# Kernel optimization log

Measured on AMD Instinct MI355X. Metric: run time of the kernel, lower is better.

Reference implementation:

```python
import jax, jax.numpy as jnp
from jax import lax
import numpy as np

D_MODEL = 2048
BATCH = 4
SEQ = 8192
DEPTH = 4
DEC_BATCH = 8
DEC_SEQ = 32
PAST_LEN = 1024

CHUNK = 64
CONV_DIM = D_MODEL // 4
CONV_WIDTH = 3
ATT_HEAD_DIM = 128
ATT_DIM = D_MODEL // 2
ATT_HEADS = ATT_DIM // ATT_HEAD_DIM
BAND_CHUNKS = 8
BAND_PAST = BAND_CHUNKS * CHUNK
BAND_LEN = BAND_PAST + CHUNK
MAX_REL = 128
ML_HEAD_DIM = 128
ML_DIM = D_MODEL // 4
ML_HEADS = ML_DIM // ML_HEAD_DIM
D_FF = 4 * D_MODEL
EPS = 1e-6
NEG_INF = -1e30
IN_SPLITS = (CONV_DIM, CONV_DIM, CONV_DIM, ATT_DIM, ATT_DIM, ATT_DIM, ML_DIM, ML_DIM, ML_DIM, ML_DIM, ML_HEADS, ML_HEADS)
IN_DIM = sum(IN_SPLITS)


def rmsnorm(x, g):
    xf = x.astype(jnp.float32)
    y = xf * lax.rsqrt(jnp.mean(xf * xf, axis=-1, keepdims=True) + EPS)
    return (y * g.astype(jnp.float32)).astype(x.dtype)


def split_proj(proj):
    idx = [int(i) for i in np.cumsum(IN_SPLITS)[:-1]]
    return jnp.split(proj, idx, axis=-1)


def short_conv(xa, gate_b, gate_c, conv_w, buf):
    u = gate_c * xa
    u_ext = jnp.concatenate([buf.astype(u.dtype), u], axis=1)
    L = u.shape[1]
    y = sum(conv_w[j] * u_ext[:, j:j + L] for j in range(CONV_WIDTH))
    return gate_b * y, u_ext[:, -(CONV_WIDTH - 1):]


def band_attention(q, k, v, q_pos, k_pos, k_valid, rel_bias):
    s = jnp.einsum('bqhd,bkhd->bhqk', q, k).astype(jnp.float32) * (ATT_HEAD_DIM ** -0.5)
    rel = jnp.clip(q_pos[:, None] - k_pos[None, :], -MAX_REL, MAX_REL) + MAX_REL
    s = s + rel_bias.astype(jnp.float32)[:, rel][None]
    s = jnp.where(k_valid[None, None, None, :], s, NEG_INF)
    p = jax.nn.softmax(s, axis=-1)
    return jnp.einsum('bhqk,bkhd->bqhd', p.astype(v.dtype), v)


def prompt_attention(q, k, v, rel_bias):
    B, L = q.shape[0], q.shape[1]
    nc = L // CHUNK
    pad = ((0, 0), (BAND_PAST, 0), (0, 0), (0, 0))
    kp = jnp.pad(k, pad)
    vp = jnp.pad(v, pad)

    def one_chunk(c):
        start = c * CHUNK
        qc = lax.dynamic_slice_in_dim(q, start, CHUNK, axis=1)
        kb = lax.dynamic_slice_in_dim(kp, start, BAND_LEN, axis=1)
        vb = lax.dynamic_slice_in_dim(vp, start, BAND_LEN, axis=1)
        q_pos = start + jnp.arange(CHUNK)
        k_pos = start - BAND_PAST + jnp.arange(BAND_LEN)
        return band_attention(qc, kb, vb, q_pos, k_pos, k_pos >= 0, rel_bias)

    out = lax.map(one_chunk, jnp.arange(nc))
    return out.transpose(1, 0, 2, 3, 4).reshape(B, L, ATT_HEADS, ATT_HEAD_DIM)


def mlstm_chunk(state, q, k, v, log_i, log_f):
    c0, n0, m0 = state
    L = q.shape[2]
    b = jnp.cumsum(log_f, axis=-1)
    causal = jnp.tril(jnp.ones((L, L), dtype=bool))
    d = jnp.where(causal, b[..., :, None] - b[..., None, :] + log_i[..., None, :], -jnp.inf)
    inter = b + m0[..., None]
    m = jnp.maximum(inter, jnp.max(d, axis=-1))
    w_intra = jnp.exp(d - m[..., None])
    w_inter = jnp.exp(inter - m)
    s = jnp.einsum('bhtd,bhsd->bhts', q, k) * w_intra
    num = w_inter[..., None] * jnp.einsum('bhtd,bhde->bhte', q, c0) + jnp.einsum('bhts,bhse->bhte', s, v)
    den = w_inter * jnp.einsum('bhtd,bhd->bht', q, n0) + jnp.sum(s, axis=-1)
    h = num / jnp.maximum(jnp.abs(den), jnp.exp(-m))[..., None]
    b_last = b[..., -1]
    g = b_last[..., None] - b + log_i
    m_new = jnp.maximum(b_last + m0, jnp.max(g, axis=-1))
    w_state = jnp.exp(g - m_new[..., None])
    decay = jnp.exp(b_last + m0 - m_new)
    kw = k * w_state[..., None]
    c_new = decay[..., None, None] * c0 + jnp.einsum('bhsd,bhse->bhde', kw, v)
    n_new = decay[..., None] * n0 + jnp.sum(kw, axis=2)
    return (c_new, n_new, m_new), h


def mlstm_prompt(q, k, v, li, lf):
    B, L = q.shape[0], q.shape[1]
    nc = L // CHUNK

    def to_chunks4(a):
        return a.reshape(B, nc, CHUNK, ML_HEADS, ML_HEAD_DIM).transpose(1, 0, 3, 2, 4)

    def to_chunks3(a):
        return a.reshape(B, nc, CHUNK, ML_HEADS).transpose(1, 0, 3, 2)

    init = (jnp.zeros((B, ML_HEADS, ML_HEAD_DIM, ML_HEAD_DIM), jnp.float32),
            jnp.zeros((B, ML_HEADS, ML_HEAD_DIM), jnp.float32),
            jnp.zeros((B, ML_HEADS), jnp.float32))

    def step(carry, xs):
        return mlstm_chunk(carry, *xs)

    xs = (to_chunks4(q), to_chunks4(k), to_chunks4(v), to_chunks3(li), to_chunks3(lf))
    final, h = lax.scan(step, init, xs)
    h = h.transpose(1, 0, 3, 2, 4).reshape(B, L, ML_HEADS, ML_HEAD_DIM)
    return h, final


def mlstm_sample(q, k, v, li, lf, state):
    st = tuple(a.astype(jnp.float32) for a in state)
    new_state, h = mlstm_chunk(st, q.transpose(0, 2, 1, 3), k.transpose(0, 2, 1, 3), v.transpose(0, 2, 1, 3),
                               li.transpose(0, 2, 1), lf.transpose(0, 2, 1))
    return h.transpose(0, 2, 1, 3), new_state


def trunk_layer(x, conv_buf, past_k, past_v, ml_state, norm_mix_g, w_in, conv_w, q_norm_g, k_norm_g, rel_bias,
                b_igate, b_fgate, mlstm_norm_g, w_out, norm_mlp_g, w_up, w_down):
    B, L, _ = x.shape
    h = rmsnorm(x, norm_mix_g)
    xa, gb, gc, q, k, v, mq, mk, mv, mo, ig, fg = split_proj(h @ w_in)
    ya, conv_new = short_conv(xa, gb, gc, conv_w, conv_buf)
    q = rmsnorm(q.reshape(B, L, ATT_HEADS, ATT_HEAD_DIM), q_norm_g)
    k = rmsnorm(k.reshape(B, L, ATT_HEADS, ATT_HEAD_DIM), k_norm_g)
    v = v.reshape(B, L, ATT_HEADS, ATT_HEAD_DIM)
    if past_k is None:
        att = prompt_attention(q, k, v, rel_bias)
        keep = min(BAND_PAST, L)
        k_rows, v_rows = k[:, L - keep:], v[:, L - keep:]
    else:
        lc = past_k.shape[1]
        kb = jnp.concatenate([past_k.astype(k.dtype), k], axis=1)
        vb = jnp.concatenate([past_v.astype(v.dtype), v], axis=1)
        k_pos = jnp.arange(-lc, L)
        att = band_attention(q, kb, vb, jnp.arange(L), k_pos, jnp.ones((lc + L,), dtype=bool), rel_bias)
        k_rows, v_rows = k, v
    mq = mq.reshape(B, L, ML_HEADS, ML_HEAD_DIM).astype(jnp.float32)
    mk = mk.reshape(B, L, ML_HEADS, ML_HEAD_DIM).astype(jnp.float32) * (ML_HEAD_DIM ** -0.5)
    mv = mv.reshape(B, L, ML_HEADS, ML_HEAD_DIM).astype(jnp.float32)
    li = (ig + b_igate).astype(jnp.float32)
    lf = jax.nn.log_sigmoid((fg + b_fgate).astype(jnp.float32))
    if ml_state is None:
        h_ml, ml_new = mlstm_prompt(mq, mk, mv, li, lf)
    else:
        h_ml, ml_new = mlstm_sample(mq, mk, mv, li, lf, ml_state)
    yc = rmsnorm(h_ml, mlstm_norm_g.reshape(ML_HEADS, ML_HEAD_DIM)).astype(x.dtype)
    yc = yc * jax.nn.sigmoid(mo).reshape(B, L, ML_HEADS, ML_HEAD_DIM)
    mixed = jnp.concatenate([ya, att.reshape(B, L, ATT_DIM), yc.reshape(B, L, ML_DIM)], axis=-1)
    x = x + mixed @ w_out
    h2 = rmsnorm(x, norm_mlp_g)
    x = x + jnp.square(jax.nn.relu(h2 @ w_up)) @ w_down
    return x, conv_new, k_rows, v_rows, ml_new


def setup_inputs(seed: int = 0) -> dict:
    key = jax.random.key(seed)
    ks = jax.random.split(key, 24)

    def nrm(k, shape, scale):
        return jax.random.normal(k, shape, jnp.float32) * scale

    att_rows = min(BAND_PAST, PAST_LEN)
    return {
        "x_prompt": nrm(ks[0], (BATCH, SEQ, D_MODEL), 1.0),
        "x_sample": nrm(ks[1], (DEC_BATCH, DEC_SEQ, D_MODEL), 1.0),
        "cache_att_k": nrm(ks[2], (DEPTH, DEC_BATCH, att_rows, ATT_HEADS, ATT_HEAD_DIM), 1.0),
        "cache_att_v": nrm(ks[3], (DEPTH, DEC_BATCH, att_rows, ATT_HEADS, ATT_HEAD_DIM), 1.0),
        "state_conv": nrm(ks[4], (DEPTH, DEC_BATCH, CONV_WIDTH - 1, CONV_DIM), 1.0),
        "state_mlstm_c": nrm(ks[5], (DEPTH, DEC_BATCH, ML_HEADS, ML_HEAD_DIM, ML_HEAD_DIM), 0.5),
        "state_mlstm_n": nrm(ks[6], (DEPTH, DEC_BATCH, ML_HEADS, ML_HEAD_DIM), 0.5),
        "state_mlstm_m": nrm(ks[7], (DEPTH, DEC_BATCH, ML_HEADS), 1.0),
        "norm_mix_g": 1.0 + nrm(ks[8], (DEPTH, D_MODEL), 0.05),
        "w_in": nrm(ks[9], (DEPTH, D_MODEL, IN_DIM), D_MODEL ** -0.5),
        "conv_w": nrm(ks[10], (DEPTH, CONV_WIDTH, CONV_DIM), CONV_WIDTH ** -0.5),
        "q_norm_g": 1.0 + nrm(ks[11], (DEPTH, ATT_HEAD_DIM), 0.05),
        "k_norm_g": 1.0 + nrm(ks[12], (DEPTH, ATT_HEAD_DIM), 0.05),
        "rel_bias": nrm(ks[13], (DEPTH, ATT_HEADS, 2 * MAX_REL + 1), 0.2),
        "b_igate": nrm(ks[14], (DEPTH, ML_HEADS), 0.1),
        "b_fgate": jnp.linspace(3.0, 6.0, ML_HEADS, dtype=jnp.float32)[None, :] + nrm(ks[15], (DEPTH, ML_HEADS), 0.1),
        "mlstm_norm_g": 1.0 + nrm(ks[16], (DEPTH, ML_DIM), 0.05),
        "w_out": nrm(ks[17], (DEPTH, D_MODEL, D_MODEL), D_MODEL ** -0.5),
        "norm_mlp_g": 1.0 + nrm(ks[18], (DEPTH, D_MODEL), 0.05),
        "w_up": nrm(ks[19], (DEPTH, D_MODEL, D_FF), D_MODEL ** -0.5),
        "w_down": nrm(ks[20], (DEPTH, D_FF, D_MODEL), D_FF ** -0.5),
    }


def reference(x_prompt, x_sample, cache_att_k, cache_att_v, state_conv, state_mlstm_c, state_mlstm_n, state_mlstm_m,
              norm_mix_g, w_in, conv_w, q_norm_g, k_norm_g, rel_bias, b_igate, b_fgate, mlstm_norm_g, w_out,
              norm_mlp_g, w_up, w_down):
    yp, ys = x_prompt, x_sample
    pc, pk, pv, pcc, pn, pm = [], [], [], [], [], []
    sc, sk, sv, scc, sn, sm = [], [], [], [], [], []
    for l in range(DEPTH):
        params = (norm_mix_g[l], w_in[l], conv_w[l], q_norm_g[l], k_norm_g[l], rel_bias[l], b_igate[l], b_fgate[l],
                  mlstm_norm_g[l], w_out[l], norm_mlp_g[l], w_up[l], w_down[l])
        zero_buf = jnp.zeros((yp.shape[0], CONV_WIDTH - 1, CONV_DIM), yp.dtype)
        yp, cb, kr, vr, (c_, n_, m_) = trunk_layer(yp, zero_buf, None, None, None, *params)
        pc.append(cb); pk.append(kr); pv.append(vr); pcc.append(c_); pn.append(n_); pm.append(m_)
        ys, cb, kr, vr, (c_, n_, m_) = trunk_layer(ys, state_conv[l], cache_att_k[l], cache_att_v[l],
                                                   (state_mlstm_c[l], state_mlstm_n[l], state_mlstm_m[l]), *params)
        sc.append(cb); sk.append(kr); sv.append(vr); scc.append(c_); sn.append(n_); sm.append(m_)
    p_conv, p_k, p_v = jnp.stack(pc), jnp.stack(pk), jnp.stack(pv)
    p_c, p_n, p_m = jnp.stack(pcc), jnp.stack(pn), jnp.stack(pm)
    s_conv, s_k, s_v = jnp.stack(sc), jnp.stack(sk), jnp.stack(sv)
    s_c, s_n, s_m = jnp.stack(scc), jnp.stack(sn), jnp.stack(sm)
    return (yp, ys, p_conv, p_k, p_v, p_c, p_n, p_m, s_conv, s_k, s_v, s_c, s_n, s_m)
```

## Files before the change

kernel.hip:

```cpp
#include <hip/hip_runtime.h>
#include <cstdio>
#include <cstdint>

#ifndef MK_PER_PHASE
#define MK_PER_PHASE 0
#endif

#ifndef PH_EN
#define PH_EN 0x3ff
#endif
#ifndef PE_EN
#define PE_EN 0xf
#endif
#ifndef WGM_B
#define WGM_B 4
#endif
#ifndef WGM_F
#define WGM_F 4
#endif
#ifndef WGM_H
#define WGM_H 4
#endif
#ifndef WGM_I
#define WGM_I 4
// ... 437 lines not shown
        if (old + 1u == (gen + 1u) * nloc) {
            __builtin_amdgcn_fence(__ATOMIC_RELEASE, "agent");
            asm volatile("s_waitcnt vmcnt(0)" ::: "memory");
            const unsigned og = xb_add(&bar[XB_TOP], 1u);
            const unsigned tg = og / nx;
            if (og + 1u == (tg + 1u) * nx) xb_add(&bar[XB_TOPGEN], 1u);
            else XB_SPIN(xb_ld(&bar[XB_TOPGEN]) == tg, bar);
            __builtin_amdgcn_fence(__ATOMIC_ACQUIRE, "agent");
            xb_add(&bar[XB_XGEN(b.x)], 1u);
            asm volatile("s_waitcnt vmcnt(0)" ::: "memory");
        } else {
            XB_SPIN(xb_ld(&bar[XB_XGEN(b.x)]) == gen, bar);
            __builtin_amdgcn_fence(__ATOMIC_ACQUIRE, "agent");
            asm volatile("s_waitcnt vmcnt(0)" ::: "memory");
        }
    }
    __syncthreads();
}

#define KSWZ(row, colB) ((row) * 256 + ((colB) ^ (((row) & 7) << 4)))
__device__ __forceinline__ int crow(int r, int hi) { return (r & 3) + 8 * (r >> 2) + 4 * hi; }
__device__ __forceinline__ int v_st(int k, int c) { const int kk = (k & ~0xC) | ((k & 4) << 1) | ((k & 8) >> 1); return ((kk >> 3) * 4 + (c >> 5)) * 512 + ((kk & 7) * 32 + (c & 31)) * 2; }
__device__ __forceinline__ int v_rd_base(int lane) { return ((lane & 3) << 3) | (((lane >> 2) & 3) << 6) | (((lane >> 4) & 1) << 5) | (((lane >> 5) & 1) << 8); }
constexpr int v_rd_off(int d0, int ks, int half) { return d0 * 512 + ks * 4096 + half * 2048; }
template <int OFF> __device__ __forceinline__ s16x4 tr_read(int vb) {
    s16x4 r; asm volatile("ds_read_b64_tr_b16 %0, %1 offset:%2" : "=&v"(r) : "v"(vb), "i"(OFF) : "memory"); return r;
}
#define PKLH(L, H) (bf16x8){L[0], L[1], L[2], L[3], H[0], H[1], H[2], H[3]}
template <int D0> __device__ __forceinline__ void pv_one(f32x16& od, int vb, bf16x8 pa0, bf16x8 pa1, bf16x8 pa2, bf16x8 pa3) {
    const s16x4 l0 = tr_read<v_rd_off(D0, 0, 0)>(vb), h0 = tr_read<v_rd_off(D0, 0, 1)>(vb), l1 = tr_read<v_rd_off(D0, 1, 0)>(vb), h1 = tr_read<v_rd_off(D0, 1, 1)>(vb);
    const s16x4 l2 = tr_read<v_rd_off(D0, 2, 0)>(vb), h2 = tr_read<v_rd_off(D0, 2, 1)>(vb), l3 = tr_read<v_rd_off(D0, 3, 0)>(vb), h3 = tr_read<v_rd_off(D0, 3, 1)>(vb);
    asm volatile("s_waitcnt lgkmcnt(0)" ::: "memory"); SBAR();
    od = __builtin_amdgcn_mfma_f32_32x32x16_bf16(pa0, PKLH(l0, h0), od, 0, 0, 0);
    od = __builtin_amdgcn_mfma_f32_32x32x16_bf16(pa1, PKLH(l1, h1), od, 0, 0, 0);
    od = __builtin_amdgcn_mfma_f32_32x32x16_bf16(pa2, PKLH(l2, h2), od, 0, 0, 0);
    od = __builtin_amdgcn_mfma_f32_32x32x16_bf16(pa3, PKLH(l3, h3), od, 0, 0, 0);
}
__device__ __forceinline__ void pv_d0(f32x16* o, int vb, bf16x8 pa0, bf16x8 pa1, bf16x8 pa2, bf16x8 pa3) {
    pv_one<0>(o[0], vb, pa0, pa1, pa2, pa3); pv_one<1>(o[1], vb, pa0, pa1, pa2, pa3); pv_one<2>(o[2], vb, pa0, pa1, pa2, pa3); pv_one<3>(o[3], vb, pa0, pa1, pa2, pa3);
}
template <int D0, int KS> __device__ __forceinline__ bf16x8 tr_frag(int vb) {
    const s16x4 l = tr_read<v_rd_off(D0, KS, 0)>(vb), h = tr_read<v_rd_off(D0, KS, 1)>(vb);
    return PKLH(l, h);
}
__device__ __forceinline__ void qkt(f32x16& p0, f32x16& p1, int Ks  , const bf16x8* qr, int r32, int hi) {
    p0 = f32x16{}; p1 = f32x16{};
#pragma unroll
    for (int d0 = 0; d0 < 8; ++d0) { const int cb = (d0 * 16 + hi * 8) * 2;
        const bf16x8 b0 = *(const LAS bf16x8*)(uintptr_t)(unsigned)(Ks + KSWZ(r32, cb));
        const bf16x8 b1 = *(const LAS bf16x8*)(uintptr_t)(unsigned)(Ks + KSWZ(32 + r32, cb));
        p0 = __builtin_amdgcn_mfma_f32_32x32x16_bf16(b0, qr[d0], p0, 0, 0, 0);
        p1 = __builtin_amdgcn_mfma_f32_32x32x16_bf16(b1, qr[d0], p1, 0, 0, 0); }
}
#define PK4(P, BASE, OUT) do { unsigned a0 = cvtpk(P[BASE + 0], P[BASE + 1]), a1 = cvtpk(P[BASE + 2], P[BASE + 3]);   \
    unsigned b0 = cvtpk(P[BASE + 4], P[BASE + 5]), b1 = cvtpk(P[BASE + 6], P[BASE + 7]);                              \
    auto r0 = __builtin_amdgcn_permlane32_swap(a0, b0, false, false); auto r1 = __builtin_amdgcn_permlane32_swap(a1, b1, false, false); \
    u32x4 w = {r0[0], r1[0], r0[1], r1[1]}; OUT = *reinterpret_cast<bf16x8*>(&w); } while (0)
__device__ __forceinline__ float half_swap_add(float v) { auto rr = __builtin_amdgcn_permlane32_swap(__float_as_uint(v), __float_as_uint(v), false, false); return __uint_as_float(rr[0]) + __uint_as_float(rr[1]); }
__device__ __forceinline__ float half_swap_max(float v) { auto rr = __builtin_amdgcn_permlane32_swap(__float_as_uint(v), __float_as_uint(v), false, false); return fmaxf(__uint_as_float(rr[0]), __uint_as_float(rr[1])); }

struct Args {
    const float* x_prompt; const float* x_sample; const float* cache_k; const float* cache_v; const float* state_conv; const float* state_c; const float* state_n; const float* state_m;
    const float* norm_mix_g; const float* w_in; const float* conv_w; const float* q_norm_g; const float* k_norm_g; const float* rel_bias; const float* b_igate; const float* b_fgate;
    const float* mlstm_norm_g; const float* w_out; const float* norm_mlp_g; const float* w_up; const float* w_down;
    float* out; unsigned char* ws; int ph_lo, ph_hi, rep, pad;
};
struct Ctx {
    LAS unsigned char* lds; int tid, lane, wave, G, vcu;
};
constexpr int NPH_LAYER = 9, NPHASES = DEPTH * NPH_LAYER;
__device__ __forceinline__ int hw_tid(int wave) { int ln; asm volatile("v_mbcnt_lo_u32_b32 %0, -1, 0\n\tv_mbcnt_hi_u32_b32 %0, -1, %0" : "=v"(ln)); return wave * 64 + ln; }
__device__ __forceinline__ Ctx relaunder(const Ctx& c) { Ctx d = c; const int t = hw_tid(c.wave); d.tid = t; d.lane = t & 63; return d; }

__device__ __forceinline__ void transpose_item(const float* W, int K, int ldn, int nblk, bf16* WT, LAS float* scr, int item, int lane, const float* gain = nullptr) {
    const int kb = item / nblk, nb = item % nblk, k0 = 64 * kb, n0 = 32 * nb;
    const int c = lane & 7;
    f32x4 g0 = (f32x4){1.f, 1.f, 1.f, 1.f}, g1 = g0;
    if (gain) { g0 = *(const f32x4*)(gain + k0 + 8 * c); g1 = *(const f32x4*)(gain + k0 + 8 * c + 4); }
#pragma unroll 8
    for (int i = 0; i < 32; ++i) { const int kk = 2 * i + (lane >> 5); scr[kk * 33 + (lane & 31)] = W[(size_t)(k0 + kk) * ldn + n0 + (lane & 31)]; }
    LDS_WAIT(); asm volatile("" ::: "memory");
#pragma unroll
    for (int j = 0; j < 4; ++j) { const int n = (lane >> 3) + 8 * j; const LAS float* s = scr + (8 * c) * 33 + n;
        u32x4 o; o.x = cvtpk(s[0 * 33] * g0[0], s[1 * 33] * g0[1]); o.y = cvtpk(s[2 * 33] * g0[2], s[3 * 33] * g0[3]); o.z = cvtpk(s[4 * 33] * g1[0], s[5 * 33] * g1[1]); o.w = cvtpk(s[6 * 33] * g1[2], s[7 * 33] * g1[3]);
        *(GAS u32x4*)(WT + (size_t)(n0 + n) * K + k0 + 8 * c) = o; }
    LDS_WAIT(); asm volatile("" ::: "memory");
}
__device__ __forceinline__ void convert_weights(const Args& a, const Ctx& c, int l) {
    LAS float* scr = (LAS float*)(c.lds + c.wave * 16384);
    const size_t wo = (size_t)(l & 1) * WSET;
    const int gw = c.vcu * NWAVES + c.wave, NGW = c.G * NWAVES;
    constexpr int I_IN = (D / 64) * (NPROJ / 32), I_OUT = (D / 64) * (D / 32), I_UP = (D / 64) * (FF / 32), I_DN = (FF / 64) * (D / 32), I_L = I_IN + I_OUT + I_UP + I_DN;
    for (int it = gw; it < I_L; it += NGW) {
        int r = it;
        if (r < I_IN) { transpose_item(a.w_in + (size_t)l * D * IN_DIM, D, IN_DIM, NPROJ / 32, (bf16*)(a.ws + WS_WIN + wo), scr, r, c.lane, a.norm_mix_g + (size_t)l * D); continue; } r -= I_IN;
        if (r < I_OUT) { transpose_item(a.w_out + (size_t)l * D * D, D, D, D / 32, (bf16*)(a.ws + WS_WOUT + wo), scr, r, c.lane); continue; } r -= I_OUT;
        if (r < I_UP) { transpose_item(a.w_up + (size_t)l * D * FF, D, FF, FF / 32, (bf16*)(a.ws + WS_WUP + wo), scr, r, c.lane, a.norm_mlp_g + (size_t)l * D); continue; } r -= I_UP;
        transpose_item(a.w_down + (size_t)l * FF * D, FF, D, D / 32, (bf16*)(a.ws + WS_WDN + wo), scr, r, c.lane);
    }
}
struct ConvJob { const float* w_in; const float* w_out; const float* w_up; const float* w_down; const float* g_mix; const float* g_mlp; unsigned char* ws; int l, gw, ngw; };
constexpr int CV_I_IN = (D / 64) * (NPROJ / 32), CV_I_OUT = (D / 64) * (D / 32), CV_I_UP = (D / 64) * (FF / 32), CV_I_DN = (FF / 64) * (D / 32), CV_I_L = CV_I_IN + CV_I_OUT + CV_I_UP + CV_I_DN;
struct ConvItem { const float* W; bf16* WT; int gsel; int K, ldn, nblk, r; };
constexpr int GT0_OFF = 116736, GT1_OFF = SCR_OFF + 2048;
__device__ __forceinline__ ConvItem conv_item(const ConvJob& j, int it) {
    const int l = j.l; const size_t wo = (size_t)(l & 1) * WSET; int r = it; ConvItem x;
// ... 402 lines not shown
      for (int d0 = 0; d0 < 8; ++d0) qr[d0] = *(const bf16x8*)(Qw + d0 * 16); }
    if (qgain) {
        float f[8][8]; float ss = 0.f;
#pragma unroll
        for (int d0 = 0; d0 < 8; ++d0) { const u32x4 w = *reinterpret_cast<const u32x4*>(&qr[d0]);
            f[d0][0] = bflo(w.x); f[d0][1] = bfhi(w.x); f[d0][2] = bflo(w.y); f[d0][3] = bfhi(w.y); f[d0][4] = bflo(w.z); f[d0][5] = bfhi(w.z); f[d0][6] = bflo(w.w); f[d0][7] = bfhi(w.w);
#pragma unroll
            for (int i = 0; i < 8; ++i) ss += f[d0][i] * f[d0][i]; }
        ss = half_swap_add(ss);
        const float rq = fast_rsqrt(ss * (1.f / HD) + EPS);
#pragma unroll
        for (int d0 = 0; d0 < 8; ++d0) { const f32x4 g0 = *(const f32x4*)(qgain + d0 * 16 + hi * 8), g1 = *(const f32x4*)(qgain + d0 * 16 + hi * 8 + 4);
            u32x4 s; s.x = cvtpk(f[d0][0] * rq * g0[0], f[d0][1] * rq * g0[1]); s.y = cvtpk(f[d0][2] * rq * g0[2], f[d0][3] * rq * g0[3]);
            s.z = cvtpk(f[d0][4] * rq * g1[0], f[d0][5] * rq * g1[1]); s.w = cvtpk(f[d0][6] * rq * g1[2], f[d0][7] * rq * g1[3]);
            qr[d0] = *reinterpret_cast<bf16x8*>(&s); }
    }
#pragma unroll
    for (int d0 = 0; d0 < 8; ++d0) { u32x4 w = *reinterpret_cast<u32x4*>(&qr[d0]); asm volatile("" : "+v"(w)); qr[d0] = *reinterpret_cast<bf16x8*>(&w); }
    asm volatile("" ::: "memory");
    const bool skew = wid >= 4;
    bf16x8 pa0 = bf16x8{}, pa1 = bf16x8{}, pa2 = bf16x8{}, pa3 = bf16x8{};
    int sk = 0, sv = 0;
    bool pact = false;
    for (int j = 0; j < NT; ++j) {
        if (j + 1 < NT) RING_WAIT_BAR(4); else RING_WAIT_BAR(0);
#define STEP_FILL() do { if (j + 2 < NT) { const int fk = sk >= 1 ? sk - 1 : 2, fv = sv >= 2 ? sv - 2 : sv + 2; const int tf = TIDX(j + 2); ATT_FILL(Kh + tf * tile_step, Vh + tf * tile_step, fk, fv); } } while (0)
        const int jt = TIDX(j);
        const bool act = (jt >= alo && jt <= ahi);
        if (skew && pact) { const int svp = sv >= 1 ? sv - 1 : 3; pv_d0(o, ldsb + VRING + svp * 16384 + v_rd_base(lane), pa0, pa1, pa2, pa3); }
        pact = act;
        if (act) { ATT_SCORE_SOFTMAX(jt, sk); } else STEP_FILL();
        if (!skew && act) pv_d0(o, ldsb + VRING + sv * 16384 + v_rd_base(lane), pa0, pa1, pa2, pa3);
        sk = sk == 2 ? 0 : sk + 1; sv = (sv + 1) & 3;
    }
    if (skew && pact) { const int svp = sv >= 1 ? sv - 1 : 3; pv_d0(o, ldsb + VRING + svp * 16384 + v_rd_base(lane), pa0, pa1, pa2, pa3); }
#undef STEP_FILL
#undef TIDX
#undef ATT_FILL
    if (hi == 0) li_l[r32] = l_reg;
    RING_WAIT_BAR(0);
    const int ost = ldsb + wid * 8192;
#pragma unroll
    for (int r = 0; r < 16; ++r) { const int orow = crow(r, hi); const float rl = __builtin_amdgcn_rcpf(li_l[orow]);
#pragma unroll
        for (int d0 = 0; d0 < 4; ++d0) *(LAS bf16*)(uintptr_t)(unsigned)(ost + orow * 256 + (d0 * 32 + r32) * 2) = (bf16)(cvtpk(o[d0][r] * rl, 0.f) & 0xffffu); }
    asm volatile("s_waitcnt lgkmcnt(0)" ::: "memory");
    if (do_store) {
#pragma unroll
        for (int i = 0; i < 8; ++i) { const int ch = i * 64 + lane, row = ch >> 4, c16 = ch & 15;
            const u32x4 w = *(const LAS u32x4*)(uintptr_t)(unsigned)(ost + row * 256 + c16 * 16);
            *(u32x4*)(Ob + (size_t)(qrow + row) * LDO + c16 * 8) = w; }
    }
}
__device__ __forceinline__ void attn_stream(const Args& a, const Ctx& c, int l, const bool docv, const ConvJob& cvj, int& cvk) {
    constexpr int NATT = NB * NH * 32;
    if (c.vcu >= NATT) return;
    int tid = c.tid; asm volatile("" : "+v"(tid));
    const int wid = c.wave, lane = tid & 63, r32 = lane & 31, hi = lane >> 5;
    const int ldsb = (int)(uintptr_t)c.lds;
    constexpr int VRING = 49152;
    LAS float* wsf = (LAS float*)(c.lds + 114688) + wid * 64; LAS float* li_l = wsf; LAS float* al_l = wsf + 32;
    LAS float* BR = (LAS float*)(c.lds + SCR_OFF);
    const bf16* PROJ = (const bf16*)(a.ws + WS_BIG); bf16* MIX = (bf16*)(a.ws + WS_H);
    const int gq = c.vcu & 31, h = (c.vcu >> 5) & 7, b0 = c.vcu >> 8, db = c.G >> 8, nun = (NB - b0 + db - 1) / db;
    const int c0 = 4 * gq, jstart = c0 >= 8 ? 0 : 8 - c0, NT = 12 - jstart, ci = wid >> 1;
    const int alo = ci - jstart < 0 ? 0 : ci - jstart, ahi = ci + 8 - jstart, kend = NT * 64;
    const int R0 = (ci + 8 - jstart) * 64 + (wid & 1) * 32, rot = gq >= 2 ? (8 * gq + 8) % 12 : 0, qrow = wid * 32;
    const float* bias_g = a.rel_bias + (size_t)(l * NH + h) * 257;
    constexpr int LDK = NPROJ, LDO = D;
    asm volatile("s_waitcnt lgkmcnt(0)" ::: "memory"); __builtin_amdgcn_s_barrier(); asm volatile("" ::: "memory");
    const DmaMap dm = dma_map(lane, wid, LDK);
    const size_t tile_step = (size_t)64 * LDK;
    const unsigned dbase = (unsigned)ldsb + (unsigned)wid * 1024u;
#define ATT_FILL(kt_, vt_, sk_, sv_) do { const unsigned dk_ = dbase + (unsigned)(sk_) * 16384u, dv_ = dbase + VRING + (unsigned)(sv_) * 16384u; \
        glds16s(kt_, dm.k0, dk_); glds16s(kt_, dm.k1, dk_ + 8192u); glds16s(vt_, dm.v0, dv_); glds16s(vt_, dm.v1, dv_ + 8192u); } while (0)
#define TIDX(s_) ((s_) + rot - (((s_) + rot) >= NT ? NT : 0))
    const bf16* Qb = PROJ + (size_t)(b0 * SEQ + c0 * 64) * NPROJ + C_Q + h * HD;
    const bf16* Kh = PROJ + (size_t)(b0 * SEQ + (c0 - 8 + jstart) * 64) * NPROJ + C_K + h * HD;
    const bf16* Vh = PROJ + (size_t)(b0 * SEQ + (c0 - 8 + jstart) * 64) * NPROJ + C_V + h * HD;
    bf16* Ob = MIX + (size_t)(b0 * SEQ + c0 * 64) * D + 512 + h * HD;
    const size_t dproj = (size_t)db * SEQ * NPROJ, dmix = (size_t)db * SEQ * D;
    { const int t0_ = TIDX(0), t1_ = TIDX(1);
      ATT_FILL(Kh + t0_ * tile_step, Vh + t0_ * tile_step, 0, 0);
      ATT_FILL(Kh + t1_ * tile_step, Vh + t1_ * tile_step, 1, 1); }
    if (tid < 321) { const int i = tid - 64; BR[tid] = bias_g[256 - (i < 0 ? 0 : i)] * LOG2E; }
    bf16x8 qr[8];
    { const bf16* Qw = Qb + (size_t)(qrow + r32) * NPROJ + hi * 8;
#pragma unroll
      for (int d0 = 0; d0 < 8; ++d0) qr[d0] = *(const bf16x8*)(Qw + d0 * 16); }
    const bool skew = wid >= 4;
    int sk = 0, sv = 0;
#define Q_CONSUME() do { _Pragma("unroll") for (int d0 = 0; d0 < 8; ++d0) { u32x4 w = *reinterpret_cast<u32x4*>(&qr[d0]); asm volatile("" : "+v"(w)); qr[d0] = *reinterpret_cast<bf16x8*>(&w); } asm volatile("" ::: "memory"); } while (0)
    Q_CONSUME();
#pragma unroll 1
    for (int ui = 0; ui < nun; ++ui) {
        const bool has_next = ui + 1 < nun;
        const bf16* Khn = Kh + dproj; const bf16* Vhn = Vh + dproj;
        float m_reg = -1e30f, l_reg = 0.f; f32x16 o[4] = {f32x16{}, f32x16{}, f32x16{}, f32x16{}};
        bf16x8 pa0 = bf16x8{}, pa1 = bf16x8{}, pa2 = bf16x8{}, pa3 = bf16x8{};
        bool pact = false, skipw = false;
        for (int j = 0; j < NT; ++j) {
            if (!skipw) { if (j + 1 < NT || has_next) RING_WAIT_BAR(4); else RING_WAIT_BAR(0); }
            skipw = false;
#define STEP_FILL() do { const int fk = sk >= 1 ? sk - 1 : 2, fv = sv >= 2 ? sv - 2 : sv + 2;                                                                  \
                if (j + 2 < NT) { const int tf = TIDX(j + 2); ATT_FILL(Kh + tf * tile_step, Vh + tf * tile_step, fk, fv); }                                         \
                else if (has_next) { const int tf = TIDX(j + 2 - NT); ATT_FILL(Khn + tf * tile_step, Vhn + tf * tile_step, fk, fv); } } while (0)
            const int jt = TIDX(j);
            const bool act = (jt >= alo && jt <= ahi);
            const bool ppv = skew && pact;
            if (ppv) { const int svp = sv >= 1 ? sv - 1 : 3; pv_d0(o, ldsb + VRING + svp * 16384 + v_rd_base(lane), pa0, pa1, pa2, pa3); }
            pact = act;
            if (act) { ATT_SCORE_SOFTMAX(jt, sk); } else STEP_FILL();
            if (!skew && act) pv_d0(o, ldsb + VRING + sv * 16384 + v_rd_base(lane), pa0, pa1, pa2, pa3);
            sk = sk == 2 ? 0 : sk + 1; sv = (sv + 1) & 3;
            const int cit = cvj.gw + cvk * cvj.ngw;
            if (docv && !act && !ppv && j + 1 < NT && cit < CV_I_L) {
                float cvv[32]; conv_load(cvj, cit, lane, cvv); ++cvk;
                if (j + 2 < NT || has_next) RING_WAIT_BAR(36); else RING_WAIT_BAR(32);
                conv_finish(cvj, cit, lane, cvv, c.lds);
                skipw = true;
            }
        }
        if (skew && pact) { const int svp = sv >= 1 ? sv - 1 : 3; pv_d0(o, ldsb + VRING + svp * 16384 + v_rd_base(lane), pa0, pa1, pa2, pa3); }
#undef STEP_FILL
        if (has_next) { const bf16* Qw = Qb + dproj + (size_t)(qrow + r32) * NPROJ + hi * 8;
#pragma unroll
            for (int d0 = 0; d0 < 8; ++d0) qr[d0] = *(const bf16x8*)(Qw + d0 * 16); }
        if (hi == 0) li_l[r32] = l_reg;
        asm volatile("s_waitcnt lgkmcnt(0)" ::: "memory"); __builtin_amdgcn_s_barrier(); asm volatile("" ::: "memory");
        const int ost = ldsb + VRING + (((wid < 4 ? sv + 2 : sv + 3) & 3) * 16384) + (wid & 3) * 4096;
#pragma unroll
        for (int hf = 0; hf < 2; ++hf) {
#pragma unroll
            for (int r = 0; r < 16; ++r) { const int orow = crow(r, hi); const float rl = __builtin_amdgcn_rcpf(li_l[orow]);
#pragma unroll
                for (int dd = 0; dd < 2; ++dd) *(LAS bf16*)(uintptr_t)(unsigned)(ost + orow * 128 + (dd * 32 + r32) * 2) = (bf16)(cvtpk(o[2 * hf + dd][r] * rl, 0.f) & 0xffffu); }
            asm volatile("s_waitcnt lgkmcnt(0)" ::: "memory");
#pragma unroll
            for (int i = 0; i < 4; ++i) { const int ch = i * 64 + lane, row = ch >> 3, c16 = ch & 7;
                const u32x4 w = *(const LAS u32x4*)(uintptr_t)(unsigned)(ost + row * 128 + c16 * 16);
                *(u32x4*)(Ob + (size_t)(qrow + row) * LDO + hf * 64 + c16 * 8) = w; }
            asm volatile("s_waitcnt lgkmcnt(0)" ::: "memory");
        }
        Qb += dproj; Kh += dproj; Vh += dproj; Ob += dmix;
        if (has_next) Q_CONSUME();
    }
#undef Q_CONSUME
#undef TIDX
#undef ATT_FILL
}
#undef ATT_SCORE_SOFTMAX

__device__ __forceinline__ void m3_unit(const Args& a, const Ctx& c, int l, int unit) {
    const int g = unit & 31, bh = unit >> 5, b = bh >> 2, h = bh & 3;
    const bf16* PROJ = (const bf16*)(a.ws + WS_BIG); bf16* MIX = (bf16*)(a.ws + WS_H);
    const float* GATE = (const float*)(a.ws + WS_GATE);
    int tid = c.tid; asm volatile("" : "+v"(tid));
    const int wid = c.wave, lane = tid & 63, r32 = lane & 31, hi = lane >> 5;
    LAS float* scr = (LAS float*)(c.lds + SCR_OFF);
    LAS float* A_S = scr;
    LAS float* M_T = scr + 256;
    LAS float* B_T = scr + 512;
    LAS float* N0L = scr + 768;
    LAS float* TOT = scr + 896;
    const int ldsb = (int)(uintptr_t)c.lds;
    LAS float* wsf = (LAS float*)(c.lds + 98304) + wid * 64;
    const int row0 = b * SEQ + g * 256;
    const float m0 = ((const float*)(a.ws + WS_MSC))[(size_t)unit * 4 + 2];
    asm volatile("s_waitcnt vmcnt(0) lgkmcnt(0)" ::: "memory"); __builtin_amdgcn_s_barrier(); asm volatile("" ::: "memory");
    const DmaMap dm = dma_map(lane, wid, NPROJ); const DmaMap dc = dma_map(lane, wid, HD);
    const bf16* kt = PROJ + (size_t)row0 * NPROJ + C_MK + h * HD; const bf16* vt = PROJ + (size_t)row0 * NPROJ + C_MV + h * HD;
    const bf16* C0 = (const bf16*)(a.ws + WS_C0) + (size_t)unit * HD * HD;
    const size_t tile_step = (size_t)64 * NPROJ;
    dma_fill(c.lds, 0, wid, kt, dm.k0, dm.k1, vt, dm.v0, dm.v1);
    dma_fill(c.lds, 1, wid, kt + tile_step, dm.k0, dm.k1, vt + tile_step, dm.v0, dm.v1);
    bf16x8 qr[8];
    const int trow = wid * 32 + r32;
    { const bf16* Qw = PROJ + (size_t)(row0 + trow) * NPROJ + C_MQ + h * HD + hi * 8;
#pragma unroll
      for (int d0 = 0; d0 < 8; ++d0) qr[d0] = *(const bf16x8*)(Qw + d0 * 16); }
    u32x4 mo8[8];
#pragma unroll
    for (int i = 0; i < 8; ++i) { const int ch = i * 64 + lane, row = ch >> 4, col = (ch & 15) * 8; mo8[i] = *(const u32x4*)(PROJ + (size_t)(row0 + wid * 32 + row) * NPROJ + C_MO + h * HD + col); }
    float li = 0.f, lf = 0.f;
    if (tid < 256) { li = GATE[(size_t)(row0 + tid) * 8 + h]; lf = GATE[(size_t)(row0 + tid) * 8 + 4 + h]; }
    if (tid < 128) N0L[tid] = ((const float*)(a.ws + WS_N0))[(size_t)unit * HD + tid];
    const float bc = scan256_sum(lf, tid, lane, wid, TOT);
    const float as = li - bc;
    const float cm = scan256_max(tid < 256 ? as : -3.0e38f, tid, lane, wid, TOT);
    if (tid < 256) { A_S[tid] = as; M_T[tid] = fmaxf(m0, cm); B_T[tid] = bc; }
    __syncthreads();
    const float Mt = M_T[trow];
    f32x16 o[4] = {f32x16{}, f32x16{}, f32x16{}, f32x16{}};
    float rowsum = 0.f, qn = 0.f;
    const float winter = fast_exp(m0 - Mt);
    const int ci = wid >> 1;
    int slot = 0;
#pragma unroll 1
    for (int j = 0; j < 4; ++j) {
        RING_WAIT_BAR(4);
        { const int fs = slot >= 1 ? slot - 1 : 2;
          if (j + 2 < 4) dma_fill(c.lds, fs, wid, kt + (size_t)(j + 2) * tile_step, dm.k0, dm.k1, vt + (size_t)(j + 2) * tile_step, dm.v0, dm.v1);
          else if (j == 2) dma_fill(c.lds, fs, wid, C0, dc.v0, dc.v1, C0 + 64 * HD, dc.v0, dc.v1); }
        const int S_lds = ldsb + slot * 32768;
// ... 126 lines not shown
      for (int i = 0; i < 8; ++i) acc[i] = 0.f;
      for (int d0 = 0; d0 < 128; d0 += 16) { float cv[16];
#pragma unroll
          for (int j = 0; j < 16; ++j) cv[j] = C0[(size_t)(d0 + j) * HD + e];
#pragma unroll
          for (int j = 0; j < 16; j += 4)
#pragma unroll
              for (int i = 0; i < 8; ++i) { const f32x4 q4 = *(const LAS f32x4*)(Q + (tg * 8 + i) * P + d0 + j); acc[i] += (q4.x * cv[j] + q4.y * cv[j + 1]) + (q4.z * cv[j + 2] + q4.w * cv[j + 3]); } }
      __syncthreads();
#pragma unroll
      for (int i = 0; i < 8; ++i) { const int t = tg * 8 + i; float v = acc[i] * WIN[t];
          for (int s = 0; s <= t; ++s) v += S[t * 33 + s] * V[s * P + e];
          HB[t * P + e] = v * DEN[t]; } }
    __syncthreads();
    { const int t = tid >> 4, e0 = (tid & 15) * 8; float ss = 0.f;
      const f32x4 h0 = *(const LAS f32x4*)(HB + t * P + e0), h1 = *(const LAS f32x4*)(HB + t * P + e0 + 4);
      ss = (h0.x * h0.x + h0.y * h0.y) + (h0.z * h0.z + h0.w * h0.w) + (h1.x * h1.x + h1.y * h1.y) + (h1.z * h1.z + h1.w * h1.w);
      ss += shx(ss, 1, lane); ss += shx(ss, 2, lane); ss += shx(ss, 4, lane); ss += shx(ss, 8, lane);
      const float rstd = fast_rsqrt(ss * (1.f / HD) + EPS);
      const u32x4 mo = *(const u32x4*)(PROJ + (size_t)(row0 + t) * NPROJ + C_MO + h * HD + e0);
      const float* gn = a.mlstm_norm_g + (size_t)l * 512 + h * HD + e0;
      const f32x4 g0 = *(const f32x4*)gn, g1 = *(const f32x4*)(gn + 4);
      float y[8] = {h0.x * g0.x, h0.y * g0.y, h0.z * g0.z, h0.w * g0.w, h1.x * g1.x, h1.y * g1.y, h1.z * g1.z, h1.w * g1.w};
      const float mf[8] = {bflo(mo.x), bfhi(mo.x), bflo(mo.y), bfhi(mo.y), bflo(mo.z), bfhi(mo.z), bflo(mo.w), bfhi(mo.w)};
#pragma unroll
      for (int k = 0; k < 8; ++k) y[k] = y[k] * rstd * (1.0f / (1.0f + fast_exp(-mf[k])));
      u32x4 w; w.x = cvtpk(y[0], y[1]); w.y = cvtpk(y[2], y[3]); w.z = cvtpk(y[4], y[5]); w.w = cvtpk(y[6], y[7]);
      *(u32x4*)(MIX + (size_t)(row0 + t) * D + 1536 + h * HD + e0) = w; }
    { const float decay = SC[3]; const int dg = tg * 32; float acc[32];
#pragma unroll
      for (int i = 0; i < 32; ++i) acc[i] = C0[(size_t)(dg + i) * HD + e] * decay;
      for (int s = 0; s < 32; ++s) { const float vv = V[s * P + e] * WST[s];
#pragma unroll
          for (int i = 0; i < 32; i += 4) { const f32x4 k4 = *(const LAS f32x4*)(Kk + s * P + dg + i); acc[i] += k4.x * vv; acc[i + 1] += k4.y * vv; acc[i + 2] += k4.z * vv; acc[i + 3] += k4.w * vv; } }
      float* oc = a.out + O_SC + sidx * HD * HD;
#pragma unroll
      for (int i = 0; i < 32; ++i) oc[(size_t)(dg + i) * HD + e] = acc[i];
      if (tid < 128) { float v = decay * N0[tid]; for (int s = 0; s < 32; ++s) v += WST[s] * Kk[s * P + tid]; a.out[O_SN + sidx * HD + tid] = v; }
      if (tid == 0) a.out[O_SM + sidx] = SC[2]; }
}

__device__ __forceinline__ void phase_e(const Args& a, const Ctx& c_in0, int l) {
    const Ctx c = relaunder(c_in0);
    const bf16* PROJ = (const bf16*)(a.ws + WS_BIG); bf16* MIX = (bf16*)(a.ws + WS_H);
    constexpr int NATT = NB * NH * 32;
#if (PE_EN & 1)
    const bool hasjob = l + 1 < DEPTH;
    const ConvJob job{a.w_in, a.w_out, a.w_up, a.w_down, a.norm_mix_g, a.norm_mlp_g, a.ws, l + 1, c.vcu * NWAVES + c.wave, c.G * NWAVES}; int cvk = 0;
    if (hasjob) {
        __syncthreads();
        *(LAS f32x4*)(c.lds + GT0_OFF + c.tid * 16) = *(const f32x4*)(a.norm_mix_g + (size_t)(l + 1) * D + c.tid * 4);
        *(LAS f32x4*)(c.lds + GT1_OFF + c.tid * 16) = *(const f32x4*)(a.norm_mlp_g + (size_t)(l + 1) * D + c.tid * 4);
    }
    if ((c.G & 255) == 0) attn_stream(a, c, l, hasjob, job, cvk);
    else
    for (int u = c.vcu; u < NATT; u += c.G) {
        const int gq = u & 31, bhh = u >> 5, b = bhh >> 3, h = bhh & 7;
        const int c0 = 4 * gq, jstart = c0 >= 8 ? 0 : 8 - c0, NT = 12 - jstart, ci = c.wave >> 1;
        const int krow0 = b * SEQ + (c0 - 8 + jstart) * 64;
        const int alo = ci - jstart, ahi = ci + 8 - jstart;
        const int R0 = (ci + 8 - jstart) * 64 + (c.wave & 1) * 32;
        attn_unit(c, PROJ + (size_t)(b * SEQ + c0 * 64) * NPROJ + C_Q + h * HD, NPROJ, c.wave * 32, PROJ + (size_t)krow0 * NPROJ + C_K + h * HD, PROJ + (size_t)krow0 * NPROJ + C_V + h * HD, NPROJ,
                  NT, alo < 0 ? 0 : alo, ahi, NT * 64, R0, a.rel_bias + (size_t)(l * NH + h) * 257, MIX + (size_t)(b * SEQ + c0 * 64) * D + 512 + h * HD, D, true, nullptr,
                  gq >= 2 ? (8 * gq + 8) % 12 : 0);
    }
    if (hasjob) { while (conv_step(job, cvk, c.lane, c.lds)) {} }
#endif
#if (PE_EN & 4)
    for (int u = c.vcu; u < 16 * NGRP; u += c.G) m3_unit(a, c, l, u);
#endif
}
__device__ __forceinline__ void sample_kv_prep(const Args& a, const Ctx& c, int l, int b, int h) {
    int tid = c.tid; asm volatile("" : "+v"(tid));
    const int lane = tid & 63, row = tid >> 4, c8 = (tid & 15) * 8;
    const bf16* PROJ = (const bf16*)(a.ws + WS_BIG);
    bf16* SK = (bf16*)(a.ws + WS_SK + (size_t)(l & 1) * SKV_IMG); bf16* SV = (bf16*)(a.ws + WS_SV + (size_t)(l & 1) * SKV_IMG);
    const size_t ro = (size_t)(MP + b * SSEQ + row) * NPROJ + h * HD + c8;
    const u32x4 kq = *(const u32x4*)(PROJ + ro + C_K), vq = *(const u32x4*)(PROJ + ro + C_V);
    float x[8] = {bflo(kq.x), bfhi(kq.x), bflo(kq.y), bfhi(kq.y), bflo(kq.z), bfhi(kq.z), bflo(kq.w), bfhi(kq.w)};
    float ss = 0.f;
#pragma unroll
    for (int i = 0; i < 8; ++i) ss += x[i] * x[i];
    ss += shx(ss, 1, lane); ss += shx(ss, 2, lane); ss += shx(ss, 4, lane); ss += shx(ss, 8, lane);
    const float rk = fast_rsqrt(ss * (1.f / HD) + EPS);
    const float* gk = a.k_norm_g + l * HD + c8; const f32x4 g0 = *(const f32x4*)gk, g1 = *(const f32x4*)(gk + 4);
    x[0] *= rk * g0[0]; x[1] *= rk * g0[1]; x[2] *= rk * g0[2]; x[3] *= rk * g0[3]; x[4] *= rk * g1[0]; x[5] *= rk * g1[1]; x[6] *= rk * g1[2]; x[7] *= rk * g1[3];
    u32x4 o; o.x = cvtpk(x[0], x[1]); o.y = cvtpk(x[2], x[3]); o.z = cvtpk(x[4], x[5]); o.w = cvtpk(x[6], x[7]);
    const size_t io = ((size_t)b * SKV_ROWS + 512 + row) * 1024 + h * HD + c8;
    *(u32x4*)(SK + io) = o; *(u32x4*)(SV + io) = vq;
    const size_t oo = ((size_t)(l * SBATCH + b) * SSEQ + row) * 1024 + h * HD + c8;
    float* ok = a.out + O_SK + oo; float* ov = a.out + O_SV + oo;
    *(f32x4*)ok = (f32x4){x[0], x[1], x[2], x[3]}; *(f32x4*)(ok + 4) = (f32x4){x[4], x[5], x[6], x[7]};
    *(f32x4*)ov = (f32x4){bflo(vq.x), bfhi(vq.x), bflo(vq.y), bfhi(vq.y)}; *(f32x4*)(ov + 4) = (f32x4){bflo(vq.z), bfhi(vq.z), bflo(vq.w), bfhi(vq.w)};
    asm volatile("s_waitcnt vmcnt(0)" ::: "memory"); __syncthreads();
}
__device__ __forceinline__ void sample_mixers(const Args& a, const Ctx& c, int l) {
    const bf16* PROJ = (const bf16*)(a.ws + WS_BIG); bf16* MIX = (bf16*)(a.ws + WS_H);
#if (PE_EN & 2)
    for (int su = c.vcu; su < SBATCH * NH; su += c.G) {
        const int b = su >> 3, h = su & 7;
        sample_kv_prep(a, c, l, b, h);
        const bf16* SK = (const bf16*)(a.ws + WS_SK + (size_t)(l & 1) * SKV_IMG) + (size_t)b * SKV_ROWS * 1024 + h * HD; const bf16* SV = (const bf16*)(a.ws + WS_SV + (size_t)(l & 1) * SKV_IMG) + (size_t)b * SKV_ROWS * 1024 + h * HD;
        attn_unit(c, PROJ + (size_t)(MP + b * SSEQ) * NPROJ + C_Q + h * HD, NPROJ, 0, SK, SV, 1024, 9, 0, 8, 544, 512, a.rel_bias + (size_t)(l * NH + h) * 257,
                  MIX + (size_t)(MP + b * SSEQ) * D + 512 + h * HD, D, c.wave == 0, a.q_norm_g + l * HD);
    }
#endif
#if (PE_EN & 8)
// ... 156 lines not shown
```

Before: 13.03 ms.

## Replace online softmax max tracking with static bound from QK-norm gains and bias

The streaming attention path computes a static upper bound on the logits from the max absolute QK-norm gains and the max relative bias. It folds that bound into the bias table, so the per-tile running max and rescaling of the online softmax are removed and a fixed exp2 offset is used instead. A guard keeps the old generic path when the bound is too large to be safe for float range. The QK^T LDS reads are also software-pipelined with explicit lgkmcnt waits. The risk is underflow of the exp terms when actual logits fall far below the bound.

Measured after the change: 12.97 ms. Within noise of the previous version (-0.5%).

```diff
diff --git a/kernel.hip b/kernel.hip
--- a/kernel.hip
+++ b/kernel.hip
@@ -513,6 +513,23 @@
         p0 = __builtin_amdgcn_mfma_f32_32x32x16_bf16(b0, qr[d0], p0, 0, 0, 0);
         p1 = __builtin_amdgcn_mfma_f32_32x32x16_bf16(b1, qr[d0], p1, 0, 0, 0); }
 }
+#define QK_RD(d0_, A_, B_) do { const int cb_ = ((d0_) * 16 + hi * 8) * 2; A_ = *(const LAS bf16x8*)(uintptr_t)(unsigned)(Ks + KSWZ(r32, cb_)); B_ = *(const LAS bf16x8*)(uintptr_t)(unsigned)(Ks + KSWZ(32 + r32, cb_)); } while (0)
+#define QK_MM(d0_, A_, B_) do { p0 = __builtin_amdgcn_mfma_f32_32x32x16_bf16(A_, qr[d0_], p0, 0, 0, 0); p1 = __builtin_amdgcn_mfma_f32_32x32x16_bf16(B_, qr[d0_], p1, 0, 0, 0); } while (0)
+#define QK_WAIT(n_) do { SBAR(); asm volatile("s_waitcnt lgkmcnt(" #n_ ")" ::: "memory"); SBAR(); } while (0)
+__device__ __forceinline__ void qkt_b(f32x16& p0, f32x16& p1, int Ks  , const bf16x8* qr, int r32, int hi) {
+    p0 = f32x16{}; p1 = f32x16{};
+    bf16x8 a0, b0, a1, b1, a2, b2, a3, b3, a4, b4, a5, b5;
+    QK_RD(0, a0, b0); QK_RD(1, a1, b1); QK_RD(2, a2, b2); QK_RD(3, a3, b3);
+    QK_WAIT(4); QK_MM(0, a0, b0); QK_MM(1, a1, b1);
+    QK_RD(4, a4, b4); QK_RD(5, a5, b5);
+    QK_WAIT(4); QK_MM(2, a2, b2); QK_MM(3, a3, b3);
+    QK_RD(6, a0, b0); QK_RD(7, a1, b1);
+    QK_WAIT(4); QK_MM(4, a4, b4); QK_MM(5, a5, b5);
+    QK_WAIT(0); QK_MM(6, a0, b0); QK_MM(7, a1, b1);
+}
+#undef QK_RD
+#undef QK_MM
+#undef QK_WAIT
 #define PK4(P, BASE, OUT) do { unsigned a0 = cvtpk(P[BASE + 0], P[BASE + 1]), a1 = cvtpk(P[BASE + 2], P[BASE + 3]);   \
     unsigned b0 = cvtpk(P[BASE + 4], P[BASE + 5]), b1 = cvtpk(P[BASE + 6], P[BASE + 7]);                              \
     auto r0 = __builtin_amdgcn_permlane32_swap(a0, b0, false, false); auto r1 = __builtin_amdgcn_permlane32_swap(a1, b1, false, false); \
@@ -1021,7 +1038,24 @@
             *(u32x4*)(Ob + (size_t)(qrow + row) * LDO + c16 * 8) = w; }
     }
 }
-__device__ __forceinline__ void attn_stream(const Args& a, const Ctx& c, int l, const bool docv, const ConvJob& cvj, int& cvk) {
+#define ATT_SCORE_FIXED(j, slotk)                                                                                                             \
+    {   const int K_lds = ldsb + (slotk) * 16384;                                                                                              \
+        f32x16 p0, p1; qkt_b(p0, p1, K_lds, qr, r32, hi);                                                                                       \
+        STEP_FILL();                                                                                                                           \
+        const int Rl = R0 + r32 - 64 * (j);                                                                                                   \
+        const int relmin = R0 - 64 * (j) - 63;                                                                                                \
+        if (relmin >= 128) { const float bc = BR[0];                                                                                           \
+            _Pragma("unroll") for (int r = 0; r < 16; ++r) { p0[r] = __builtin_amdgcn_exp2f(fma_s(p0[r], ATT_C, bc)); p1[r] = __builtin_amdgcn_exp2f(fma_s(p1[r], ATT_C, bc)); } \
+        } else {                                                                                                                               \
+            const LAS float* bp = BR + (64 + 128 - Rl + 4 * hi);                                                                               \
+            _Pragma("unroll") for (int r = 0; r < 16; ++r) { p0[r] = __builtin_amdgcn_exp2f(fma_s(p0[r], ATT_C, bp[(r & 3) + 8 * (r >> 2)])); p1[r] = __builtin_amdgcn_exp2f(fma_s(p1[r], ATT_C, bp[32 + (r & 3) + 8 * (r >> 2)])); } \
+        }                                                                                                                                      \
+        float ps0 = add_s(p0[0], p1[0]), ps1 = add_s(p0[1], p1[1]);                                                                            \
+        _Pragma("unroll") for (int r = 2; r < 16; r += 2) { ps0 = add_s(ps0, add_s(p0[r], p1[r])); ps1 = add_s(ps1, add_s(p0[r + 1], p1[r + 1])); } \
+        l_reg = add_s(l_reg, add_s(ps0, ps1));                             \
+        PK4(p0, 0, pa0); PK4(p0, 8, pa1); PK4(p1, 0, pa2); PK4(p1, 8, pa3);                                                                    \
+    }
+__device__ __forceinline__ void attn_stream(const Args& a, const Ctx& c, int l, const float Mref, const bool docv, const ConvJob& cvj, int& cvk) {
     constexpr int NATT = NB * NH * 32;
     if (c.vcu >= NATT) return;
     int tid = c.tid; asm volatile("" : "+v"(tid));
@@ -1052,7 +1086,7 @@
     { const int t0_ = TIDX(0), t1_ = TIDX(1);
       ATT_FILL(Kh + t0_ * tile_step, Vh + t0_ * tile_step, 0, 0);
       ATT_FILL(Kh + t1_ * tile_step, Vh + t1_ * tile_step, 1, 1); }
-    if (tid < 321) { const int i = tid - 64; BR[tid] = bias_g[256 - (i < 0 ? 0 : i)] * LOG2E; }
+    if (tid < 321) { const int i = tid - 64; BR[tid] = bias_g[256 - (i < 0 ? 0 : i)] * LOG2E - Mref; }
     bf16x8 qr[8];
     { const bf16* Qw = Qb + (size_t)(qrow + r32) * NPROJ + hi * 8;
 #pragma unroll
@@ -1065,7 +1099,7 @@
     for (int ui = 0; ui < nun; ++ui) {
         const bool has_next = ui + 1 < nun;
         const bf16* Khn = Kh + dproj; const bf16* Vhn = Vh + dproj;
-        float m_reg = -1e30f, l_reg = 0.f; f32x16 o[4] = {f32x16{}, f32x16{}, f32x16{}, f32x16{}};
+        float l_reg = 0.f; f32x16 o[4] = {f32x16{}, f32x16{}, f32x16{}, f32x16{}};
         bf16x8 pa0 = bf16x8{}, pa1 = bf16x8{}, pa2 = bf16x8{}, pa3 = bf16x8{};
         bool pact = false, skipw = false;
         for (int j = 0; j < NT; ++j) {
@@ -1079,7 +1113,7 @@
             const bool ppv = skew && pact;
             if (ppv) { const int svp = sv >= 1 ? sv - 1 : 3; pv_d0(o, ldsb + VRING + svp * 16384 + v_rd_base(lane), pa0, pa1, pa2, pa3); }
             pact = act;
-            if (act) { ATT_SCORE_SOFTMAX(jt, sk); } else STEP_FILL();
+            if (act) { ATT_SCORE_FIXED(jt, sk); } else STEP_FILL();
             if (!skew && act) pv_d0(o, ldsb + VRING + sv * 16384 + v_rd_base(lane), pa0, pa1, pa2, pa3);
             sk = sk == 2 ? 0 : sk + 1; sv = (sv + 1) & 3;
             const int cit = cvj.gw + cvk * cvj.ngw;
@@ -1095,6 +1129,7 @@
         if (has_next) { const bf16* Qw = Qb + dproj + (size_t)(qrow + r32) * NPROJ + hi * 8;
 #pragma unroll
             for (int d0 = 0; d0 < 8; ++d0) qr[d0] = *(const bf16x8*)(Qw + d0 * 16); }
+        l_reg = half_swap_add(l_reg);
         if (hi == 0) li_l[r32] = l_reg;
         asm volatile("s_waitcnt lgkmcnt(0)" ::: "memory"); __builtin_amdgcn_s_barrier(); asm volatile("" ::: "memory");
         const int ost = ldsb + VRING + (((wid < 4 ? sv + 2 : sv + 3) & 3) * 16384) + (wid & 3) * 4096;
@@ -1119,6 +1154,7 @@
 #undef ATT_FILL
 }
 #undef ATT_SCORE_SOFTMAX
+#undef ATT_SCORE_FIXED
 
 __device__ __forceinline__ void m3_unit(const Args& a, const Ctx& c, int l, int unit) {
     const int g = unit & 31, bh = unit >> 5, b = bh >> 2, h = bh & 3;
@@ -1351,7 +1387,14 @@
         *(LAS f32x4*)(c.lds + GT0_OFF + c.tid * 16) = *(const f32x4*)(a.norm_mix_g + (size_t)(l + 1) * D + c.tid * 4);
         *(LAS f32x4*)(c.lds + GT1_OFF + c.tid * 16) = *(const f32x4*)(a.norm_mlp_g + (size_t)(l + 1) * D + c.tid * 4);
     }
-    if ((c.G & 255) == 0) attn_stream(a, c, l, hasjob, job, cvk);
+    float Mref;
+    { const float* gq_ = a.q_norm_g + l * HD; const float* gk_ = a.k_norm_g + l * HD; const float* bs_ = a.rel_bias + (size_t)(l * NH + ((c.vcu >> 5) & 7)) * 257;
+      float gqm = fmaxf(fabsf(gq_[c.lane]), fabsf(gq_[c.lane + 64])), gkm = fmaxf(fabsf(gk_[c.lane]), fabsf(gk_[c.lane + 64]));
+      float bm = fmaxf(fmaxf(bs_[c.lane], bs_[c.lane + 64]), fmaxf(bs_[c.lane + 128], bs_[c.lane + 192])); bm = fmaxf(bm, bs_[256]);
+#pragma unroll
+      for (int o_ = 1; o_ < 64; o_ <<= 1) { gqm = fmaxf(gqm, shx(gqm, o_, c.lane)); gkm = fmaxf(gkm, shx(gkm, o_, c.lane)); bm = fmaxf(bm, shx(bm, o_, c.lane)); }
+      Mref = 16.5f * gqm * gkm + bm * LOG2E; }
+    if ((c.G & 255) == 0 && Mref <= 100.f) attn_stream(a, c, l, Mref, hasjob, job, cvk);
     else
     for (int u = c.vcu; u < NATT; u += c.G) {
         const int gq = u & 31, bhh = u >> 5, b = bhh >> 3, h = bhh & 7;
```
